# Kernel tuning notes

Measured on AMD Instinct MI355X. Metric: run time of the kernel, lower is better.

Reference implementation:

```python
import math, functools
import jax, jax.numpy as jnp
from jax import lax

D_MODEL = 1024
BATCH = 16
SEQ = 2048
DEPTH = 2
DEC_BATCH = 16
DEC_SEQ = 16
PAST_LEN = 2048

CHUNK = 64
HEAD_DIM = 64
N_MIXERS = 2
A_HEADS = 16
A_LEFT_CHUNKS = 8
A_REL_CLIP = 128
B_Q_HEADS = 16
B_KV_HEADS = 4
B_WINDOW = 128
B_LEFT_CHUNKS = B_WINDOW // CHUNK
D_FF = 2816
ROPE_THETA = 10000.0
LN_EPS = 1e-5
DEEPNORM_ALPHA = (2.0 * DEPTH) ** 0.25
DEEPNORM_BETA = (8.0 * DEPTH) ** -0.25
N_A_LAYERS = (DEPTH + 1) // 2
N_B_LAYERS = DEPTH // 2


def _layer_norm(x, g, b):
    xf = x.astype(jnp.float32)
    mu = jnp.mean(xf, axis=-1, keepdims=True)
    var = jnp.mean(jnp.square(xf - mu), axis=-1, keepdims=True)
    y = (xf - mu) * lax.rsqrt(var + LN_EPS) * g.astype(jnp.float32) + b.astype(jnp.float32)
    return y.astype(x.dtype)


def _post_norm(x, sub, g, b):
    return _layer_norm(DEEPNORM_ALPHA * x + sub, g, b)


def _swiglu(x, w_in, w_down):
    gate, up = jnp.split(x @ w_in, 2, axis=-1)
    return (jax.nn.silu(gate) * up) @ w_down


def _rope(x, pos):
    half = HEAD_DIM // 2
    inv = ROPE_THETA ** (-jnp.arange(half, dtype=jnp.float32) / half)
    ang = pos.astype(jnp.float32)[:, None] * inv[None, :]
    cos = jnp.cos(ang)[None, :, None, :]
    sin = jnp.sin(ang)[None, :, None, :]
    xf = x.astype(jnp.float32)
    x1, x2 = xf[..., :half], xf[..., half:]
    return jnp.concatenate([x1 * cos - x2 * sin, x2 * cos + x1 * sin], axis=-1).astype(x.dtype)


def _split_qkv(h, hq, hkv):
    bsz, t, _ = h.shape
    q, k, v = jnp.split(h, [hq * HEAD_DIM, (hq + hkv) * HEAD_DIM], axis=-1)
    return (q.reshape(bsz, t, hq, HEAD_DIM), k.reshape(bsz, t, hkv, HEAD_DIM),
            v.reshape(bsz, t, hkv, HEAD_DIM))


def _rel_bias(table, q_off, k_off):
    rel = jnp.clip(q_off[:, None] - k_off[None, :], -A_REL_CLIP, A_REL_CLIP) + A_REL_CLIP
    return table.astype(jnp.float32)[:, rel][:, None]


def _attend(q, k, v, valid, bias, sinks):
    s = jnp.einsum("bqhgd,bkhd->bhgqk", q, k, preferred_element_type=jnp.float32) * (HEAD_DIM ** -0.5)
    if bias is not None:
        s = s + bias
    if valid is not None:
        s = jnp.where(valid, s, -jnp.inf)
    if sinks is None:
        p = jax.nn.softmax(s, axis=-1)
    else:
        sk = sinks.astype(jnp.float32)[None, :, :, None, None]
        m = jnp.maximum(jnp.max(s, axis=-1, keepdims=True), sk)
        e = jnp.exp(s - m)
        p = e / (jnp.sum(e, axis=-1, keepdims=True) + jnp.exp(sk - m))
    return jnp.einsum("bhgqk,bkhd->bqhgd", p.astype(v.dtype), v)


def _band_attention(q, k, v, n_left, bias, sinks):
    bsz, s_len, hkv, g, hd = q.shape
    n_chunks = s_len // CHUNK
    pad = n_left * CHUNK
    band = pad + CHUNK
    kp = jnp.pad(k, ((0, 0), (pad, 0), (0, 0), (0, 0)))
    vp = jnp.pad(v, ((0, 0), (pad, 0), (0, 0), (0, 0)))
    qc = jnp.moveaxis(q.reshape(bsz, n_chunks, CHUNK, hkv, g, hd), 1, 0)
    offs = jnp.arange(band) - pad

    def one_chunk(args):
        c, qb = args
        start = c * CHUNK
        kb = lax.dynamic_slice_in_dim(kp, start, band, axis=1)
        vb = lax.dynamic_slice_in_dim(vp, start, band, axis=1)
        valid = (start + offs >= 0)[None, :]
        return _attend(qb, kb, vb, valid, bias, sinks)

    out = lax.map(one_chunk, (jnp.arange(n_chunks), qc))
    return jnp.moveaxis(out, 0, 1).reshape(bsz, s_len, hkv * g * hd)


def _mixer_a_prompt(x, w_qkv, w_o, table):
    bsz, s_len, _ = x.shape
    q, k, v = _split_qkv(x @ w_qkv, A_HEADS, A_HEADS)
    pad = A_LEFT_CHUNKS * CHUNK
    bias = _rel_bias(table, jnp.arange(CHUNK), jnp.arange(pad + CHUNK) - pad)
    o = _band_attention(q.reshape(bsz, s_len, A_HEADS, 1, HEAD_DIM), k, v, A_LEFT_CHUNKS, bias, None)
    keep = min(pad, s_len)
    return o @ w_o, k[:, s_len - keep:], v[:, s_len - keep:]


def _mixer_a_step(x, w_qkv, w_o, table, k_cache, v_cache):
    bsz, t, _ = x.shape
    q, k, v = _split_qkv(x @ w_qkv, A_HEADS, A_HEADS)
    lc = k_cache.shape[1]
    kk = jnp.concatenate([k_cache, k], axis=1)
    vv = jnp.concatenate([v_cache, v], axis=1)
    bias = _rel_bias(table, jnp.arange(t), jnp.arange(lc + t) - lc)
    o = _attend(q.reshape(bsz, t, A_HEADS, 1, HEAD_DIM), kk, vv, None, bias, None)
    return o.reshape(bsz, t, A_HEADS * HEAD_DIM) @ w_o, k, v


def _mixer_b_prompt(x, w_qkv, w_o, sinks):
    bsz, s_len, _ = x.shape
    q, k, v = _split_qkv(x @ w_qkv, B_Q_HEADS, B_KV_HEADS)
    pos = jnp.arange(s_len)
    q, k = _rope(q, pos), _rope(k, pos)
    g = B_Q_HEADS // B_KV_HEADS
    o = _band_attention(q.reshape(bsz, s_len, B_KV_HEADS, g, HEAD_DIM), k, v, B_LEFT_CHUNKS,
                        None, sinks.reshape(B_KV_HEADS, g))
    keep = min(B_WINDOW, s_len)
    return o @ w_o, k[:, s_len - keep:], v[:, s_len - keep:]


def _mixer_b_step(x, w_qkv, w_o, sinks, k_cache, v_cache):
    bsz, t, _ = x.shape
    q, k, v = _split_qkv(x @ w_qkv, B_Q_HEADS, B_KV_HEADS)
    pos = PAST_LEN + jnp.arange(t)
    q, k = _rope(q, pos), _rope(k, pos)
    g = B_Q_HEADS // B_KV_HEADS
    kk = jnp.concatenate([k_cache, k], axis=1)
    vv = jnp.concatenate([v_cache, v], axis=1)
    o = _attend(q.reshape(bsz, t, B_KV_HEADS, g, HEAD_DIM), kk, vv, None, None,
                sinks.reshape(B_KV_HEADS, g))
    return o.reshape(bsz, t, B_Q_HEADS * HEAD_DIM) @ w_o, k, v


def _macaron_layer(x, i, mixer, ln_g, ln_b, w_ffn_in, w_ffn_down):
    x = _post_norm(x, 0.5 * _swiglu(x, w_ffn_in[i, 0], w_ffn_down[i, 0]), ln_g[i, 0], ln_b[i, 0])
    m, k_new, v_new = mixer(x)
    x = _post_norm(x, m, ln_g[i, 1], ln_b[i, 1])
    x = _post_norm(x, 0.5 * _swiglu(x, w_ffn_in[i, 1], w_ffn_down[i, 1]), ln_g[i, 2], ln_b[i, 2])
    return x, k_new, v_new


def setup_inputs(seed: int = 0) -> dict:
    key = jax.random.key(seed)
    ks = jax.random.split(key, 16)
    f32 = jnp.float32

    def nrm(k, shape, scale):
        return scale * jax.random.normal(k, shape, f32)

    la = min(A_LEFT_CHUNKS * CHUNK, PAST_LEN)
    lb = min(B_WINDOW, PAST_LEN)
    qkv_b_cols = (B_Q_HEADS + 2 * B_KV_HEADS) * HEAD_DIM
    return {
        "x_prompt": nrm(ks[0], (BATCH, SEQ, D_MODEL), 1.0),
        "x_sample": nrm(ks[1], (DEC_BATCH, DEC_SEQ, D_MODEL), 1.0),
        "cache_a_k": nrm(ks[2], (N_A_LAYERS, DEC_BATCH, la, A_HEADS, HEAD_DIM), 1.0),
        "cache_a_v": nrm(ks[3], (N_A_LAYERS, DEC_BATCH, la, A_HEADS, HEAD_DIM), 1.0),
        "cache_b_k": nrm(ks[4], (N_B_LAYERS, DEC_BATCH, lb, B_KV_HEADS, HEAD_DIM), 1.0),
        "cache_b_v": nrm(ks[5], (N_B_LAYERS, DEC_BATCH, lb, B_KV_HEADS, HEAD_DIM), 1.0),
        "ln_g": 1.0 + nrm(ks[6], (DEPTH, 3, D_MODEL), 0.02),
        "ln_b": nrm(ks[7], (DEPTH, 3, D_MODEL), 0.02),
        "w_ffn_in": nrm(ks[8], (DEPTH, 2, D_MODEL, 2 * D_FF), D_MODEL ** -0.5),
        "w_ffn_down": nrm(ks[9], (DEPTH, 2, D_FF, D_MODEL), DEEPNORM_BETA * D_FF ** -0.5),
        "w_qkv_a": nrm(ks[10], (N_A_LAYERS, D_MODEL, 3 * A_HEADS * HEAD_DIM), D_MODEL ** -0.5),
        "w_o_a": nrm(ks[11], (N_A_LAYERS, A_HEADS * HEAD_DIM, D_MODEL),
                     DEEPNORM_BETA * (A_HEADS * HEAD_DIM) ** -0.5),
        "rel_bias_a": nrm(ks[12], (N_A_LAYERS, A_HEADS, 2 * A_REL_CLIP + 1), 0.5),
        "w_qkv_b": nrm(ks[13], (N_B_LAYERS, D_MODEL, qkv_b_cols), D_MODEL ** -0.5),
        "w_o_b": nrm(ks[14], (N_B_LAYERS, B_Q_HEADS * HEAD_DIM, D_MODEL),
                     DEEPNORM_BETA * (B_Q_HEADS * HEAD_DIM) ** -0.5),
        "sinks_b": nrm(ks[15], (N_B_LAYERS, B_Q_HEADS), 1.0),
    }


def reference(x_prompt, x_sample, cache_a_k, cache_a_v, cache_b_k, cache_b_v,
              ln_g, ln_b, w_ffn_in, w_ffn_down, w_qkv_a, w_o_a, rel_bias_a,
              w_qkv_b, w_o_b, sinks_b):
    xp, xs = x_prompt, x_sample
    ak_p, av_p, bk_p, bv_p = [], [], [], []
    ak_s, av_s, bk_s, bv_s = [], [], [], []
    for i in range(DEPTH):
        j = i // N_MIXERS
        if i % N_MIXERS == 0:
            mix_p = functools.partial(_mixer_a_prompt, w_qkv=w_qkv_a[j], w_o=w_o_a[j], table=rel_bias_a[j])
            mix_s = functools.partial(_mixer_a_step, w_qkv=w_qkv_a[j], w_o=w_o_a[j], table=rel_bias_a[j],
                                      k_cache=cache_a_k[j], v_cache=cache_a_v[j])
        else:
            mix_p = functools.partial(_mixer_b_prompt, w_qkv=w_qkv_b[j], w_o=w_o_b[j], sinks=sinks_b[j])
            mix_s = functools.partial(_mixer_b_step, w_qkv=w_qkv_b[j], w_o=w_o_b[j], sinks=sinks_b[j],
                                      k_cache=cache_b_k[j], v_cache=cache_b_v[j])
        xp, kp_new, vp_new = _macaron_layer(xp, i, mix_p, ln_g, ln_b, w_ffn_in, w_ffn_down)
        xs, ks_new, vs_new = _macaron_layer(xs, i, mix_s, ln_g, ln_b, w_ffn_in, w_ffn_down)
        if i % N_MIXERS == 0:
            ak_p.append(kp_new); av_p.append(vp_new); ak_s.append(ks_new); av_s.append(vs_new)
        else:
            bk_p.append(kp_new); bv_p.append(vp_new); bk_s.append(ks_new); bv_s.append(vs_new)
    return (xp, xs,
            jnp.stack(ak_p), jnp.stack(av_p), jnp.stack(bk_p), jnp.stack(bv_p),
            jnp.stack(ak_s), jnp.stack(av_s), jnp.stack(bk_s), jnp.stack(bv_s))
```

## Files before the change

kernel.hip:

```cpp
#include <hip/hip_runtime.h>
#include <hip/hip_cooperative_groups.h>
#include <cstdio>
#include <cstdint>
namespace cg = cooperative_groups;
namespace pg8 {
#define PG8_LAS __attribute__((address_space(3)))
typedef unsigned short bf16_t;
typedef short bf16x8 __attribute__((ext_vector_type(8)));
typedef float f32x4 __attribute__((ext_vector_type(4)));
typedef unsigned u32x4 __attribute__((ext_vector_type(4)));
constexpr int BM = 256, BK = 64, HALF = 128, HTB = HALF * BK * 2  , STAGE_BYTES = 8 * HTB, NXCD = 8, WGM = 8;

__host__ __device__ __forceinline__ int lds_byte(int r, int c) { const int st = (r >> 4) * 2 + (c >> 5), rr = r & 15, cc = c & 31, ob = rr * 64 + cc * 2; return st * 1024 + (ob ^ (((ob >> 9) & 1) << 5)); }
__host__ __device__ __forceinline__ void stage_rc(int b, int& R, int& C) { const int st = b / 1024, sb = b % 1024, swz = sb ^ (((sb >> 9) & 1) << 5); R = (st >> 1) * 16 + swz / 64; C = (st & 1) * 32 + (swz % 64) / 2; }
__host__ __device__ __forceinline__ int perm32(int rho) { const int n = rho >> 4, i = rho & 15; return 8 * (i >> 2) + 4 * n + (i & 3); }

struct Unit { int pm, pn; };
struct Gemm { const bf16_t* A; const bf16_t* Bt; int M, N, K; };

struct StaticOrder {
    int nM, nN, nwg, G, c;
    __host__ __device__ void init(int M, int N, int G_, int c_) { nM = M / BM; nN = N / BM; nwg = nM * nN; G = G_; c = c_; }
    __host__ __device__ bool next(int i, Unit& u) const {
        const long L = (long)i * G + c; if (L >= nwg) return false;
// ... 170 lines not shown


__device__ __forceinline__ unsigned f2bf(float f) { unsigned u = __builtin_bit_cast(unsigned, f); return (u + 0x7fffu + ((u >> 16) & 1u)) >> 16; }
__device__ __forceinline__ unsigned pk2(float lo, float hi) { return f2bf(lo) | (f2bf(hi) << 16); }
__device__ __forceinline__ float bfround(float f) { return __builtin_bit_cast(float, f2bf(f) << 16); }
__device__ __forceinline__ u32x2 pk4(f32x4 v) { u32x2 r; r.x = pg8::cvt_pk_bf16(v[0], v[1]); r.y = pg8::cvt_pk_bf16(v[2], v[3]); return r; }
__device__ __forceinline__ float wave_sum(float v) {
#pragma unroll
    for (int o = 1; o < 64; o <<= 1) v += __shfl_xor(v, o);
    return v;
}

namespace pg8 {
__device__ __forceinline__ void row_mean_rstd(const float* st, int row, int fq, float& mean, float& rstd) {
    const f32x4* p = (const f32x4*)(st + (unsigned)row * 32 + 8 * fq);
    const f32x4 a = p[0], b = p[1];
    float s = (a[0] + a[2]) + (b[0] + b[2]), q = (a[1] + a[3]) + (b[1] + b[3]);
    s += __shfl_xor(s, 16); s += __shfl_xor(s, 32); q += __shfl_xor(q, 16); q += __shfl_xor(q, 32);
    mean = s * (1.0f / 1024.0f);
    const float var = fmaxf(q * (1.0f / 1024.0f) - mean * mean, 0.f);
    rstd = 1.0f / sqrtf(var + 1e-5f);
}

struct EpiSwiglu {
    static constexpr bool PERM = false, AFTER_DRAIN = false;
    int w, cnt;
    __device__ __forceinline__ void operator()(const f32x4 (&acc)[2][2][4][2], const Unit& u, int wr, int wc, int fr, int fq) const {
        unsigned char* wsp = get_args()->ws;
        bf16_t* H = (bf16_t*)(wsp + WS_BIG); const float* st = cnt == 0 ? nullptr : (const float*)(wsp + ((cnt & 1) ? WS_STA : WS_STB));
        const float* c1 = (const float*)(wsp + WS_MISC) + MC_WIN + w * 2 * 5632; const float* c2 = c1 + 5632;
        const int sb0 = u.pn * 256 + wc * 32 + 4 * fq;
        const int ff0 = u.pn * 128 + wc * 16 + 4 * fq;
        const bool fold = (st != nullptr);
#pragma unroll
        for (int ai = 0; ai < 2; ++ai)
#pragma unroll
            for (int m = 0; m < 4; ++m) {
                const int row = u.pm * 256 + ai * 128 + wr * 64 + m * 16 + fr;
                float mean = 0.f, rstd = 1.f;
                if (fold) row_mean_rstd(st, row, fq, mean, rstd);
#pragma unroll
                for (int bj = 0; bj < 2; ++bj) {
                    f32x4 g = acc[ai][bj][m][0], up = acc[ai][bj][m][1];
                    if (fold) {
                        const f32x4 c1g = *(const f32x4*)(c1 + sb0 + bj * 128), c1u = *(const f32x4*)(c1 + sb0 + bj * 128 + 16);
                        const f32x4 c2g = *(const f32x4*)(c2 + sb0 + bj * 128), c2u = *(const f32x4*)(c2 + sb0 + bj * 128 + 16);
                        g = (g - mean * c1g) * rstd + c2g; up = (up - mean * c1u) * rstd + c2u;
                    }
                    f32x4 hv;
#pragma unroll
                    for (int j = 0; j < 4; ++j) hv[j] = g[j] * __builtin_amdgcn_rcpf(1.0f + __expf(-g[j])) * up[j];
                    *(u32x2*)(H + (unsigned)row * FF + ff0 + bj * 64) = pk4(hv);
                }
            }
    }
};

struct EpiResid {
    static constexpr bool PERM = false, AFTER_DRAIN = false;
    int cnt; float cs;
    __device__ __forceinline__ void operator()(const f32x4 (&acc)[2][2][4][2], const Unit& u, int wr, int wc, int fr, int fq) const {
        unsigned char* wsp = get_args()->ws;
        float* Z = get_args()->out; const float* xp = get_args()->in[0]; const float* xs = get_args()->in[1];
        const float* stp = cnt == 0 ? nullptr : (const float*)(wsp + ((cnt & 1) ? WS_STA : WS_STB)); float* stn = (float*)(wsp + ((cnt & 1) ? WS_STB : WS_STA));
        const int lni = cnt > 0 ? cnt - 1 : 0;
        const float* g = get_args()->in[6] + lni * DM; const float* b = get_args()->in[7] + lni * DM; bf16_t* Zb = (bf16_t*)(wsp + WS_ZB);
        const int col0 = u.pn * 256 + wc * 32 + 4 * fq;
        const bool first = (stp == nullptr);
#pragma unroll
        for (int ai = 0; ai < 2; ++ai)
#pragma unroll
            for (int m = 0; m < 4; ++m) {
                const int row = u.pm * 256 + ai * 128 + wr * 64 + m * 16 + fr;
                float mean = 0.f, rstd = 1.f;
                if (!first) row_mean_rstd(stp, row, fq, mean, rstd);
                const float* src = first ? (u.pm < 128 ? xp + (unsigned)row * DM : xs + (unsigned)(row - MP) * DM) : Z + (unsigned)row * DM;
                float s = 0.f, q = 0.f;
#pragma unroll
                for (int bj = 0; bj < 2; ++bj)
#pragma unroll
                    for (int n = 0; n < 2; ++n) {
                        const int col = col0 + bj * 128 + n * 16;
                        f32x4 x = *(const f32x4*)(src + col);
                        if (!first) { const f32x4 gv = *(const f32x4*)(g + col), bv = *(const f32x4*)(b + col); x = (x - mean) * rstd * gv + bv; }
                        const f32x4 zn = ALPHA * x + cs * acc[ai][bj][m][n];
                        *(f32x4*)(Z + (unsigned)row * DM + col) = zn;
                        *(u32x2*)(Zb + (unsigned)row * DM + col) = pk4(zn);
                        s += (zn[0] + zn[1]) + (zn[2] + zn[3]);
                        q += (zn[0] * zn[0] + zn[1] * zn[1]) + (zn[2] * zn[2] + zn[3] * zn[3]);
                    }
                s += __shfl_xor(s, 16); s += __shfl_xor(s, 32); q += __shfl_xor(q, 16); q += __shfl_xor(q, 32);
                if (fq == 0) *(f32x2v*)(stn + (unsigned)row * 32 + (u.pn * 4 + wc) * 2) = (f32x2v){s, q};
            }
    }
};

struct EpiQkvA {
    static constexpr bool PERM = false, AFTER_DRAIN = false;
    int cnt;
    __device__ __forceinline__ void operator()(const f32x4 (&acc)[2][2][4][2], const Unit& u, int wr, int wc, int fr, int fq) const {
        unsigned char* wsp = get_args()->ws; float* outp = get_args()->out;
        const float* st = (const float*)(wsp + ((cnt & 1) ? WS_STA : WS_STB)); const float* c1 = (const float*)(wsp + WS_MISC) + MC_QKVA; const float* c2 = c1 + 3072;
        bf16_t* Q = (bf16_t*)(wsp + WS_BIG); bf16_t* Kp = (bf16_t*)(wsp + WS_BIG + BIG_K); bf16_t* Vtp = (bf16_t*)(wsp + WS_BIG + BIG_VT); bf16_t* Ks = (bf16_t*)(wsp + WS_KSA); bf16_t* Vts = (bf16_t*)(wsp + WS_VTSA);
        float* okp = outp + OUT_AKP; float* ovp = outp + OUT_AVP; float* oks = outp + OUT_AKS; float* ovs = outp + OUT_AVS;
        const int typ = u.pn >> 2, hc0 = (u.pn & 3) * 256 + wc * 32 + 4 * fq, ns0 = u.pn * 256 + wc * 32 + 4 * fq;
        const bool sample = (u.pm == 128);
#pragma unroll
        for (int ai = 0; ai < 2; ++ai)
#pragma unroll
            for (int m = 0; m < 4; ++m) {
                const int row = u.pm * 256 + ai * 128 + wr * 64 + m * 16 + fr;
                float mean, rstd; row_mean_rstd(st, row, fq, mean, rstd);
                int b, pos; if (!sample) { b = row >> 11; pos = row & 2047; } else { const int r = row - MP; b = r >> 4; pos = r & 15; }
#pragma unroll
                for (int bj = 0; bj < 2; ++bj)
#pragma unroll
                    for (int n = 0; n < 2; ++n) {
                        const int hc = hc0 + bj * 128 + n * 16;
                        const f32x4 v = (acc[ai][bj][m][n] - mean * *(const f32x4*)(c1 + ns0 + bj * 128 + n * 16)) * rstd + *(const f32x4*)(c2 + ns0 + bj * 128 + n * 16);
                        if (typ == 0) { *(u32x2*)(Q + (unsigned)row * DM + hc) = pk4(v); }
                        else if (typ == 1) {
                            if (!sample) { *(u32x2*)(Kp + (unsigned)row * DM + hc) = pk4(v); if (pos >= 1536) *(f32x4*)(okp + ((unsigned)(b * 512 + pos - 1536) * DM + hc)) = v; }
                            else { *(u32x2*)(Ks + ((unsigned)(b * 544 + 512 + pos) * DM + hc)) = pk4(v); *(f32x4*)(oks + ((unsigned)(b * 16 + pos) * DM + hc)) = v; }
                        } else {
                            const int h = hc >> 6, d = hc & 63;
                            if (!sample) {
                                bf16_t* vt = Vtp + ((unsigned)((b * 16 + h) * 64 + d) * 2048 + pos);
#pragma unroll
                                for (int j = 0; j < 4; ++j) vt[(unsigned)j * 2048] = (bf16_t)f2bf(v[j]);
                                if (pos >= 1536) *(f32x4*)(ovp + ((unsigned)(b * 512 + pos - 1536) * DM + hc)) = v;
                            } else {
                                bf16_t* vt = Vts + ((unsigned)((b * 16 + h) * 64 + d) * 544 + 512 + pos);
#pragma unroll
                                for (int j = 0; j < 4; ++j) vt[(unsigned)j * 544] = (bf16_t)f2bf(v[j]);
                                *(f32x4*)(ovs + ((unsigned)(b * 16 + pos) * DM + hc)) = v;
                            }
                        }
                    }
            }
    }
};

struct EpiQkvB {
    static constexpr bool PERM = false, AFTER_DRAIN = false;
    int cnt;
    __device__ __forceinline__ void operator()(const f32x4 (&acc)[2][2][4][2], const Unit& u, int wr, int wc, int fr, int fq) const {
        unsigned char* wsp = get_args()->ws; float* outp = get_args()->out;
        const float* st = (const float*)(wsp + ((cnt & 1) ? WS_STA : WS_STB)); const float* c1 = (const float*)(wsp + WS_MISC) + MC_QKVB; const float* c2 = c1 + 1536; const float* rope = (const float*)(wsp + WS_MISC) + MC_ROPE;
        bf16_t* Q = (bf16_t*)(wsp + WS_BIG); bf16_t* Kp = (bf16_t*)(wsp + WS_BIG + BIG_K); bf16_t* Vtp = (bf16_t*)(wsp + WS_BIG + BIG_VT); bf16_t* Ks = (bf16_t*)(wsp + WS_KSB); bf16_t* Vts = (bf16_t*)(wsp + WS_VTSB);
        float* okp = outp + OUT_BKP; float* ovp = outp + OUT_BVP; float* oks = outp + OUT_BKS; float* ovs = outp + OUT_BVS;
        const int ns0 = u.pn * 256 + wc * 32 + 4 * fq;
        const bool sample = (u.pm == 128);
        const int dlo = 16 * (wc & 1) + 4 * fq;
#pragma unroll
        for (int ai = 0; ai < 2; ++ai)
#pragma unroll
            for (int m = 0; m < 4; ++m) {
                const int row = u.pm * 256 + ai * 128 + wr * 64 + m * 16 + fr;
                float mean, rstd; row_mean_rstd(st, row, fq, mean, rstd);
                int b, pos; if (!sample) { b = row >> 11; pos = row & 2047; } else { const int r = row - MP; b = r >> 4; pos = r & 15; }
                if (u.pn < 5) {
                    const int rp = sample ? 2048 + pos : pos;
                    const f32x4 cs0 = *(const f32x4*)(rope + ((unsigned)rp * 32 + dlo) * 2), cs1 = *(const f32x4*)(rope + ((unsigned)rp * 32 + dlo) * 2 + 4);
                    const f32x4 cc = (f32x4){cs0[0], cs0[2], cs1[0], cs1[2]}, ss = (f32x4){cs0[1], cs0[3], cs1[1], cs1[3]};
#pragma unroll
                    for (int bj = 0; bj < 2; ++bj) {
                        const f32x4 x1 = (acc[ai][bj][m][0] - mean * *(const f32x4*)(c1 + ns0 + bj * 128)) * rstd + *(const f32x4*)(c2 + ns0 + bj * 128);
                        const f32x4 x2 = (acc[ai][bj][m][1] - mean * *(const f32x4*)(c1 + ns0 + bj * 128 + 16)) * rstd + *(const f32x4*)(c2 + ns0 + bj * 128 + 16);
                        const f32x4 lo = x1 * cc - x2 * ss, hi = x2 * cc + x1 * ss;
                        const int hit = bj * 2 + (wc >> 1);
                        if (u.pn < 4) {
                            const int hc = (u.pn * 4 + hit) * 64 + dlo;
                            *(u32x2*)(Q + (unsigned)row * DM + hc) = pk4(lo); *(u32x2*)(Q + (unsigned)row * DM + hc + 32) = pk4(hi);
                        } else {
                            const int kc = hit * 64 + dlo;
                            if (!sample) {
                                *(u32x2*)(Kp + (unsigned)row * 256 + kc) = pk4(lo); *(u32x2*)(Kp + (unsigned)row * 256 + kc + 32) = pk4(hi);
                                if (pos >= 1920) { float* o = okp + ((unsigned)(b * 128 + pos - 1920) * 256 + kc); *(f32x4*)o = lo; *(f32x4*)(o + 32) = hi; }
                            } else {
                                bf16_t* kd = Ks + ((unsigned)(b * 160 + 128 + pos) * 256 + kc); *(u32x2*)kd = pk4(lo); *(u32x2*)(kd + 32) = pk4(hi);
                                float* o = oks + ((unsigned)(b * 16 + pos) * 256 + kc); *(f32x4*)o = lo; *(f32x4*)(o + 32) = hi;
                            }
                        }
                    }
                } else {
#pragma unroll
                    for (int bj = 0; bj < 2; ++bj)
#pragma unroll
                        for (int n = 0; n < 2; ++n) {
                            const int hc = bj * 128 + wc * 32 + n * 16 + 4 * fq, kvh = hc >> 6, d = hc & 63;
                            const f32x4 v = (acc[ai][bj][m][n] - mean * *(const f32x4*)(c1 + ns0 + bj * 128 + n * 16)) * rstd + *(const f32x4*)(c2 + ns0 + bj * 128 + n * 16);
                            if (!sample) {
                                bf16_t* vt = Vtp + ((unsigned)((b * 4 + kvh) * 64 + d) * 2048 + pos);
#pragma unroll
                                for (int j = 0; j < 4; ++j) vt[(unsigned)j * 2048] = (bf16_t)f2bf(v[j]);
                                if (pos >= 1920) *(f32x4*)(ovp + ((unsigned)(b * 128 + pos - 1920) * 256 + hc)) = v;
                            } else {
                                bf16_t* vt = Vts + ((unsigned)((b * 4 + kvh) * 64 + d) * 160 + 128 + pos);
#pragma unroll
                                for (int j = 0; j < 4; ++j) vt[(unsigned)j * 160] = (bf16_t)f2bf(v[j]);
                                *(f32x4*)(ovs + ((unsigned)(b * 16 + pos) * 256 + hc)) = v;
                            }
                        }
                }
            }
    }
};
}
template <bool MODE_A>
__device__ __forceinline__ void attn_wave(const bf16_t* Qrow0, int ldq, int nq, const bf16_t* Kb, int ldk, const bf16_t* Vt, int ldv,
                                          int kt0, int kt1, int nvalid, int qpos0, const float* tab, float sink, bf16_t* Orow0, int ldo, int lane) {
    const int r = lane & 31, h = lane >> 5;
    const int qr = r < nq ? r : nq - 1;
    bf16x8 qf[4];
#pragma unroll
    for (int s = 0; s < 4; ++s) qf[s] = *(const bf16x8*)(Qrow0 + (size_t)qr * ldq + 16 * s + 8 * h);
    const int pr = (r & ~12) | ((r & 4) << 1) | ((r & 8) >> 1);
    f32x16 O0, O1;
#pragma unroll
    for (int i = 0; i < 16; ++i) { O0[i] = 0.f; O1[i] = 0.f; }
    float mrun = MODE_A ? -1e30f : sink * LOG2E;
    float l = MODE_A ? 0.f : (h == 0 ? 1.f : 0.f);
    const float SC = 0.125f * LOG2E;
    const float tconst = MODE_A ? tab[256] * LOG2E : 0.f;
    for (int kt = kt0; kt < kt1; ++kt) {
        const int k0 = kt * 32;
        const bf16_t* kp = Kb + (size_t)(k0 + pr) * ldk + 8 * h;
        bf16x8 kf[4], vf[2][2];
#pragma unroll
        for (int s = 0; s < 4; ++s) kf[s] = *(const bf16x8*)(kp + 16 * s);
// ... 208 lines not shown
            if (pos < 128 || pos >= 144) *(u32x4*)(Ksb + (size_t)bp * 256 + c8 * 8) = o;
        }
        for (long i = gt; i < 16L * 4 * 20 * 64; i += NGT) {
            const int d = (int)(i & 63); long t = i >> 6; const int p8 = (int)(t % 20); t /= 20; const int h = (int)(t & 3), b = (int)(t >> 2);
            u32x4 o = (u32x4){0u, 0u, 0u, 0u};
            if (p8 < 16) { float v[8];
#pragma unroll
                for (int e = 0; e < 8; ++e) v[e] = cbv[((size_t)(b * 128 + p8 * 8 + e) * 4 + h) * 64 + d];
                o.x = pk2(v[0], v[1]); o.y = pk2(v[2], v[3]); o.z = pk2(v[4], v[5]); o.w = pk2(v[6], v[7]); }
            if (p8 < 16 || p8 >= 18) *(u32x4*)(Vtsb + ((size_t)((b * 4 + h) * 64 + d) * 160 + p8 * 8)) = o;
        }
    }
    SEAM(0);

#pragma unroll 1
    for (int s = 0; s < 14; ++s) {
        if (IN(s + 1)) {
            const int L = s / 7, k = s % 7;
            const int c = 3 * L + (k > 1) + (k > 4);
            if (false) {}
#ifndef NO_SW
            else if (k == 0 || k == 5) {
                const int w = 2 * L + (k == 5);
                pg8::Gemm g{Zb, Win + (size_t)w * 2 * FF * DM, MT, 2 * FF, DM}; pg8::StaticOrder S; S.init(MT, 2 * FF, G, bid);
                pg8::EpiSwiglu E{w, c};
                pg8::gemm_phase<pg8::EpiSwiglu, pg8::StaticOrder, true, true>(lds, g, S, E);
            }
#endif
#ifndef NO_RES
            else if (k == 1 || k == 6 || k == 4) {
                const bool wo = (k == 4);
                const bf16_t* Bt = wo ? (L == 0 ? Woa : Wob) : Wdn + (size_t)(2 * L + (k == 6)) * DM * FF;
                pg8::Gemm g{wo ? Qb : Hb, Bt, MT, DM, wo ? DM : FF}; pg8::StaticOrder S; S.init(MT, DM, G, bid);
                pg8::EpiResid E{c, wo ? 1.0f : 0.5f};
                pg8::gemm_phase<pg8::EpiResid, pg8::StaticOrder, true, true>(lds, g, S, E);
            }
#endif
#ifndef NO_QKV
            else if (k == 2) {
                if (L == 0) {
                    pg8::Gemm g{Zb, Wqkva, MT, 3072, DM}; pg8::StaticOrder S; S.init(MT, 3072, G, bid);
                    pg8::EpiQkvA E{c};
                    pg8::gemm_phase<pg8::EpiQkvA, pg8::StaticOrder, true, true>(lds, g, S, E);
                } else {
                    pg8::Gemm g{Zb, Wqkvb, MT, 1536, DM}; pg8::StaticOrder S; S.init(MT, 1536, G, bid);
                    pg8::EpiQkvB E{c};
                    pg8::gemm_phase<pg8::EpiQkvB, pg8::StaticOrder, true, true>(lds, g, S, E);
                }
            }
#endif
#ifndef NO_ATT
            else {
                int lane_o = threadIdx.x & 63; asm volatile("" : "+v"(lane_o)); const int lane = lane_o;
                for (int bu = bid; bu < 2048 + 32; bu += G) {
                    if (L == 0) {
                        if (bu < 2048) { const int b = bu >> 7, h = (bu >> 3) & 15, chunk = (bu & 7) * 4 + (wave >> 1), half = wave & 1;
                            const size_t row0 = (size_t)b * 2048 + chunk * 64 + half * 32;
                            attn_wave<true>(Qb + row0 * DM + h * 64, DM, 32, Kpb + (size_t)b * 2048 * DM + h * 64, DM, Vtpb + (size_t)((b * 16 + h) * 64) * 2048, 2048,
                                            (chunk > 8 ? chunk - 8 : 0) * 2, (chunk + 1) * 2, 1 << 30, chunk * 64 + half * 32, relb + h * 257, 0.f, Qb + row0 * DM + h * 64, DM, lane);
                        } else { const int wu = (bu - 2048) * 8 + wave, b = wu >> 4, h = wu & 15; const size_t row0 = (size_t)MP + b * 16;
                            attn_wave<true>(Qb + row0 * DM + h * 64, DM, 16, Ksa + (size_t)b * 544 * DM + h * 64, DM, Vtsa + (size_t)((b * 16 + h) * 64) * 544, 544,
                                            0, 17, 528, 512, relb + h * 257, 0.f, Qb + row0 * DM + h * 64, DM, lane);
                        }
                    } else {
                        if (bu < 2048) { const int b = bu >> 7, kvh = (bu >> 5) & 3, chunk = bu & 31, qh = kvh * 4 + (wave >> 1), half = wave & 1;
                            const size_t row0 = (size_t)b * 2048 + chunk * 64 + half * 32;
                            attn_wave<false>(Qb + row0 * DM + qh * 64, DM, 32, Kpb + (size_t)b * 2048 * 256 + kvh * 64, 256, Vtpb + (size_t)((b * 4 + kvh) * 64) * 2048, 2048,
                                             (chunk > 2 ? chunk - 2 : 0) * 2, (chunk + 1) * 2, 1 << 30, 0, nullptr, sinks[qh], Qb + row0 * DM + qh * 64, DM, lane);
                        } else { const int wu = (bu - 2048) * 8 + wave, b = wu >> 4, qh = wu & 15, kvh = qh >> 2; const size_t row0 = (size_t)MP + b * 16;
// ... 100 lines not shown
```

Before: 4.971 ms.

## Split decode rows into a dedicated split-K small GEMM before the big-tile phase

The 256 sample rows (16 streams × 16 frames) stop being padded into one 256-row tile of the main GEMM. The big-tile GEMMs now cover only the prompt rows (MP). A new split-K MFMA routine runs first: it tiles the sample rows as 32×64 pieces, gives each of 8 waves a slice of K, reduces the partials through LDS and calls a per-row epilogue. The epilogues are refactored into ctx/row_op so both paths share them. This aims to spread the small decode work across many blocks instead of one tile's worth of units. It adds two block barriers per tile and extra LDS reduction traffic.

```diff
diff --git a/kernel.hip b/kernel.hip
--- a/kernel.hip
+++ b/kernel.hip
@@ -216,190 +216,231 @@
     rstd = 1.0f / sqrtf(var + 1e-5f);
 }
 
+#define PG8_EPI_WALK() \
+    __device__ __forceinline__ void operator()(const f32x4 (&acc)[2][2][4][2], const Unit& u, int wr, int wc, int fr, int fq) const { \
+        const Ctx cx = ctx(); \
+        _Pragma("unroll") for (int ai = 0; ai < 2; ++ai) _Pragma("unroll") for (int m = 0; m < 4; ++m) { \
+            const int row = u.pm * 256 + ai * 128 + wr * 64 + m * 16 + fr; \
+            const f32x4 v[2][2] = {{acc[ai][0][m][0], acc[ai][0][m][1]}, {acc[ai][1][m][0], acc[ai][1][m][1]}}; \
+            row_op(cx, u.pm, u.pn, wc, row, fq, v); } }
+
 struct EpiSwiglu {
     static constexpr bool PERM = false, AFTER_DRAIN = false;
     int w, cnt;
-    __device__ __forceinline__ void operator()(const f32x4 (&acc)[2][2][4][2], const Unit& u, int wr, int wc, int fr, int fq) const {
-        unsigned char* wsp = get_args()->ws;
-        bf16_t* H = (bf16_t*)(wsp + WS_BIG); const float* st = cnt == 0 ? nullptr : (const float*)(wsp + ((cnt & 1) ? WS_STA : WS_STB));
-        const float* c1 = (const float*)(wsp + WS_MISC) + MC_WIN + w * 2 * 5632; const float* c2 = c1 + 5632;
-        const int sb0 = u.pn * 256 + wc * 32 + 4 * fq;
-        const int ff0 = u.pn * 128 + wc * 16 + 4 * fq;
-        const bool fold = (st != nullptr);
-#pragma unroll
-        for (int ai = 0; ai < 2; ++ai)
-#pragma unroll
-            for (int m = 0; m < 4; ++m) {
-                const int row = u.pm * 256 + ai * 128 + wr * 64 + m * 16 + fr;
-                float mean = 0.f, rstd = 1.f;
-                if (fold) row_mean_rstd(st, row, fq, mean, rstd);
-#pragma unroll
-                for (int bj = 0; bj < 2; ++bj) {
-                    f32x4 g = acc[ai][bj][m][0], up = acc[ai][bj][m][1];
-                    if (fold) {
-                        const f32x4 c1g = *(const f32x4*)(c1 + sb0 + bj * 128), c1u = *(const f32x4*)(c1 + sb0 + bj * 128 + 16);
-                        const f32x4 c2g = *(const f32x4*)(c2 + sb0 + bj * 128), c2u = *(const f32x4*)(c2 + sb0 + bj * 128 + 16);
-                        g = (g - mean * c1g) * rstd + c2g; up = (up - mean * c1u) * rstd + c2u;
-                    }
-                    f32x4 hv;
-#pragma unroll
-                    for (int j = 0; j < 4; ++j) hv[j] = g[j] * __builtin_amdgcn_rcpf(1.0f + __expf(-g[j])) * up[j];
-                    *(u32x2*)(H + (unsigned)row * FF + ff0 + bj * 64) = pk4(hv);
-                }
-            }
-    }
+    struct Ctx { bf16_t* H; const float* st; const float* c1; const float* c2; };
+    __device__ __forceinline__ Ctx ctx() const {
+        unsigned char* wsp = get_args()->ws; Ctx c;
+        c.H = (bf16_t*)(wsp + WS_BIG); c.st = cnt == 0 ? nullptr : (const float*)(wsp + ((cnt & 1) ? WS_STA : WS_STB));
+        c.c1 = (const float*)(wsp + WS_MISC) + MC_WIN + w * 2 * 5632; c.c2 = c.c1 + 5632; return c; }
+    __device__ __forceinline__ void row_op(const Ctx& cx, int pm, int pn, int wc, int row, int fq, const f32x4 (&v)[2][2]) const {
+        const int sb0 = pn * 256 + wc * 32 + 4 * fq, ff0 = pn * 128 + wc * 16 + 4 * fq;
+        const bool fold = (cx.st != nullptr);
+        float mean = 0.f, rstd = 1.f;
+        if (fold) row_mean_rstd(cx.st, row, fq, mean, rstd);
+#pragma unroll
+        for (int bj = 0; bj < 2; ++bj) {
+            f32x4 g = v[bj][0], up = v[bj][1];
+            if (fold) {
+                const f32x4 c1g = *(const f32x4*)(cx.c1 + sb0 + bj * 128), c1u = *(const f32x4*)(cx.c1 + sb0 + bj * 128 + 16);
+                const f32x4 c2g = *(const f32x4*)(cx.c2 + sb0 + bj * 128), c2u = *(const f32x4*)(cx.c2 + sb0 + bj * 128 + 16);
+                g = (g - mean * c1g) * rstd + c2g; up = (up - mean * c1u) * rstd + c2u;
+            }
+            f32x4 hv;
+#pragma unroll
+            for (int j = 0; j < 4; ++j) hv[j] = g[j] * __builtin_amdgcn_rcpf(1.0f + __expf(-g[j])) * up[j];
+            *(u32x2*)(cx.H + (unsigned)row * FF + ff0 + bj * 64) = pk4(hv);
+        }
+    }
+    PG8_EPI_WALK()
 };
 
 struct EpiResid {
     static constexpr bool PERM = false, AFTER_DRAIN = false;
     int cnt; float cs;
-    __device__ __forceinline__ void operator()(const f32x4 (&acc)[2][2][4][2], const Unit& u, int wr, int wc, int fr, int fq) const {
-        unsigned char* wsp = get_args()->ws;
-        float* Z = get_args()->out; const float* xp = get_args()->in[0]; const float* xs = get_args()->in[1];
-        const float* stp = cnt == 0 ? nullptr : (const float*)(wsp + ((cnt & 1) ? WS_STA : WS_STB)); float* stn = (float*)(wsp + ((cnt & 1) ? WS_STB : WS_STA));
+    struct Ctx { float* Z; const float* xp; const float* xs; const float* stp; const float* g; const float* b; float* stn; bf16_t* Zb; };
+    __device__ __forceinline__ Ctx ctx() const {
+        unsigned char* wsp = get_args()->ws; Ctx c;
+        c.Z = get_args()->out; c.xp = get_args()->in[0]; c.xs = get_args()->in[1];
+        c.stp = cnt == 0 ? nullptr : (const float*)(wsp + ((cnt & 1) ? WS_STA : WS_STB)); c.stn = (float*)(wsp + ((cnt & 1) ? WS_STB : WS_STA));
         const int lni = cnt > 0 ? cnt - 1 : 0;
-        const float* g = get_args()->in[6] + lni * DM; const float* b = get_args()->in[7] + lni * DM; bf16_t* Zb = (bf16_t*)(wsp + WS_ZB);
-        const int col0 = u.pn * 256 + wc * 32 + 4 * fq;
-        const bool first = (stp == nullptr);
-#pragma unroll
-        for (int ai = 0; ai < 2; ++ai)
-#pragma unroll
-            for (int m = 0; m < 4; ++m) {
-                const int row = u.pm * 256 + ai * 128 + wr * 64 + m * 16 + fr;
-                float mean = 0.f, rstd = 1.f;
-                if (!first) row_mean_rstd(stp, row, fq, mean, rstd);
-                const float* src = first ? (u.pm < 128 ? xp + (unsigned)row * DM : xs + (unsigned)(row - MP) * DM) : Z + (unsigned)row * DM;
-                float s = 0.f, q = 0.f;
-#pragma unroll
-                for (int bj = 0; bj < 2; ++bj)
-#pragma unroll
-                    for (int n = 0; n < 2; ++n) {
-                        const int col = col0 + bj * 128 + n * 16;
-                        f32x4 x = *(const f32x4*)(src + col);
-                        if (!first) { const f32x4 gv = *(const f32x4*)(g + col), bv = *(const f32x4*)(b + col); x = (x - mean) * rstd * gv + bv; }
-                        const f32x4 zn = ALPHA * x + cs * acc[ai][bj][m][n];
-                        *(f32x4*)(Z + (unsigned)row * DM + col) = zn;
-                        *(u32x2*)(Zb + (unsigned)row * DM + col) = pk4(zn);
-                        s += (zn[0] + zn[1]) + (zn[2] + zn[3]);
-                        q += (zn[0] * zn[0] + zn[1] * zn[1]) + (zn[2] * zn[2] + zn[3] * zn[3]);
-                    }
-                s += __shfl_xor(s, 16); s += __shfl_xor(s, 32); q += __shfl_xor(q, 16); q += __shfl_xor(q, 32);
-                if (fq == 0) *(f32x2v*)(stn + (unsigned)row * 32 + (u.pn * 4 + wc) * 2) = (f32x2v){s, q};
-            }
-    }
+        c.g = get_args()->in[6] + lni * DM; c.b = get_args()->in[7] + lni * DM; c.Zb = (bf16_t*)(wsp + WS_ZB); return c; }
+    __device__ __forceinline__ void row_op(const Ctx& cx, int pm, int pn, int wc, int row, int fq, const f32x4 (&v)[2][2]) const {
+        const int col0 = pn * 256 + wc * 32 + 4 * fq;
+        const bool first = (cx.stp == nullptr);
+        float mean = 0.f, rstd = 1.f;
+        if (!first) row_mean_rstd(cx.stp, row, fq, mean, rstd);
+        const float* src = first ? (pm < 128 ? cx.xp + (unsigned)row * DM : cx.xs + (unsigned)(row - MP) * DM) : cx.Z + (unsigned)row * DM;
+        float s = 0.f, q = 0.f;
+#pragma unroll
+        for (int bj = 0; bj < 2; ++bj)
+#pragma unroll
+            for (int n = 0; n < 2; ++n) {
+                const int col = col0 + bj * 128 + n * 16;
+                f32x4 x = *(const f32x4*)(src + col);
+                if (!first) { const f32x4 gv = *(const f32x4*)(cx.g + col), bv = *(const f32x4*)(cx.b + col); x = (x - mean) * rstd * gv + bv; }
+                const f32x4 zn = ALPHA * x + cs * v[bj][n];
+                *(f32x4*)(cx.Z + (unsigned)row * DM + col) = zn;
+                *(u32x2*)(cx.Zb + (unsigned)row * DM + col) = pk4(zn);
+                s += (zn[0] + zn[1]) + (zn[2] + zn[3]);
+                q += (zn[0] * zn[0] + zn[1] * zn[1]) + (zn[2] * zn[2] + zn[3] * zn[3]);
+            }
+        s += __shfl_xor(s, 16); s += __shfl_xor(s, 32); q += __shfl_xor(q, 16); q += __shfl_xor(q, 32);
+        if (fq == 0) *(f32x2v*)(cx.stn + (unsigned)row * 32 + (pn * 4 + wc) * 2) = (f32x2v){s, q};
+    }
+    PG8_EPI_WALK()
 };
 
 struct EpiQkvA {
     static constexpr bool PERM = false, AFTER_DRAIN = false;
     int cnt;
-    __device__ __forceinline__ void operator()(const f32x4 (&acc)[2][2][4][2], const Unit& u, int wr, int wc, int fr, int fq) const {
-        unsigned char* wsp = get_args()->ws; float* outp = get_args()->out;
-        const float* st = (const float*)(wsp + ((cnt & 1) ? WS_STA : WS_STB)); const float* c1 = (const float*)(wsp + WS_MISC) + MC_QKVA; const float* c2 = c1 + 3072;
-        bf16_t* Q = (bf16_t*)(wsp + WS_BIG); bf16_t* Kp = (bf16_t*)(wsp + WS_BIG + BIG_K); bf16_t* Vtp = (bf16_t*)(wsp + WS_BIG + BIG_VT); bf16_t* Ks = (bf16_t*)(wsp + WS_KSA); bf16_t* Vts = (bf16_t*)(wsp + WS_VTSA);
-        float* okp = outp + OUT_AKP; float* ovp = outp + OUT_AVP; float* oks = outp + OUT_AKS; float* ovs = outp + OUT_AVS;
-        const int typ = u.pn >> 2, hc0 = (u.pn & 3) * 256 + wc * 32 + 4 * fq, ns0 = u.pn * 256 + wc * 32 + 4 * fq;
-        const bool sample = (u.pm == 128);
-#pragma unroll
-        for (int ai = 0; ai < 2; ++ai)
-#pragma unroll
-            for (int m = 0; m < 4; ++m) {
-                const int row = u.pm * 256 + ai * 128 + wr * 64 + m * 16 + fr;
-                float mean, rstd; row_mean_rstd(st, row, fq, mean, rstd);
-                int b, pos; if (!sample) { b = row >> 11; pos = row & 2047; } else { const int r = row - MP; b = r >> 4; pos = r & 15; }
-#pragma unroll
-                for (int bj = 0; bj < 2; ++bj)
-#pragma unroll
-                    for (int n = 0; n < 2; ++n) {
-                        const int hc = hc0 + bj * 128 + n * 16;
-                        const f32x4 v = (acc[ai][bj][m][n] - mean * *(const f32x4*)(c1 + ns0 + bj * 128 + n * 16)) * rstd + *(const f32x4*)(c2 + ns0 + bj * 128 + n * 16);
-                        if (typ == 0) { *(u32x2*)(Q + (unsigned)row * DM + hc) = pk4(v); }
-                        else if (typ == 1) {
-                            if (!sample) { *(u32x2*)(Kp + (unsigned)row * DM + hc) = pk4(v); if (pos >= 1536) *(f32x4*)(okp + ((unsigned)(b * 512 + pos - 1536) * DM + hc)) = v; }
-                            else { *(u32x2*)(Ks + ((unsigned)(b * 544 + 512 + pos) * DM + hc)) = pk4(v); *(f32x4*)(oks + ((unsigned)(b * 16 + pos) * DM + hc)) = v; }
-                        } else {
-                            const int h = hc >> 6, d = hc & 63;
-                            if (!sample) {
-                                bf16_t* vt = Vtp + ((unsigned)((b * 16 + h) * 64 + d) * 2048 + pos);
-#pragma unroll
-                                for (int j = 0; j < 4; ++j) vt[(unsigned)j * 2048] = (bf16_t)f2bf(v[j]);
-                                if (pos >= 1536) *(f32x4*)(ovp + ((unsigned)(b * 512 + pos - 1536) * DM + hc)) = v;
-                            } else {
-                                bf16_t* vt = Vts + ((unsigned)((b * 16 + h) * 64 + d) * 544 + 512 + pos);
-#pragma unroll
-                                for (int j = 0; j < 4; ++j) vt[(unsigned)j * 544] = (bf16_t)f2bf(v[j]);
-                                *(f32x4*)(ovs + ((unsigned)(b * 16 + pos) * DM + hc)) = v;
-                            }
-                        }
+    struct Ctx { const float* st; const float* c1; const float* c2; bf16_t* Q; bf16_t* Kp; bf16_t* Vtp; bf16_t* Ks; bf16_t* Vts; float* outp; };
+    __device__ __forceinline__ Ctx ctx() const {
+        unsigned char* wsp = get_args()->ws; Ctx c; c.outp = get_args()->out;
+        c.st = (const float*)(wsp + ((cnt & 1) ? WS_STA : WS_STB)); c.c1 = (const float*)(wsp + WS_MISC) + MC_QKVA; c.c2 = c.c1 + 3072;
+        c.Q = (bf16_t*)(wsp + WS_BIG); c.Kp = (bf16_t*)(wsp + WS_BIG + BIG_K); c.Vtp = (bf16_t*)(wsp + WS_BIG + BIG_VT); c.Ks = (bf16_t*)(wsp + WS_KSA); c.Vts = (bf16_t*)(wsp + WS_VTSA); return c; }
+    __device__ __forceinline__ void row_op(const Ctx& cx, int pm, int pn, int wc, int row, int fq, const f32x4 (&va)[2][2]) const {
+        const int typ = pn >> 2, hc0 = (pn & 3) * 256 + wc * 32 + 4 * fq, ns0 = pn * 256 + wc * 32 + 4 * fq;
+        const bool sample = (pm == 128);
+        float* okp = cx.outp + OUT_AKP; float* ovp = cx.outp + OUT_AVP; float* oks = cx.outp + OUT_AKS; float* ovs = cx.outp + OUT_AVS;
+        float mean, rstd; row_mean_rstd(cx.st, row, fq, mean, rstd);
+        int b, pos; if (!sample) { b = row >> 11; pos = row & 2047; } else { const int r = row - MP; b = r >> 4; pos = r & 15; }
+#pragma unroll
+        for (int bj = 0; bj < 2; ++bj)
+#pragma unroll
+            for (int n = 0; n < 2; ++n) {
+                const int hc = hc0 + bj * 128 + n * 16;
+                const f32x4 v = (va[bj][n] - mean * *(const f32x4*)(cx.c1 + ns0 + bj * 128 + n * 16)) * rstd + *(const f32x4*)(cx.c2 + ns0 + bj * 128 + n * 16);
+                if (typ == 0) { *(u32x2*)(cx.Q + (unsigned)row * DM + hc) = pk4(v); }
+                else if (typ == 1) {
+                    if (!sample) { *(u32x2*)(cx.Kp + (unsigned)row * DM + hc) = pk4(v); if (pos >= 1536) *(f32x4*)(okp + ((unsigned)(b * 512 + pos - 1536) * DM + hc)) = v; }
+                    else { *(u32x2*)(cx.Ks + ((unsigned)(b * 544 + 512 + pos) * DM + hc)) = pk4(v); *(f32x4*)(oks + ((unsigned)(b * 16 + pos) * DM + hc)) = v; }
+                } else {
+                    const int h = hc >> 6, d = hc & 63;
+                    if (!sample) {
+                        bf16_t* vt = cx.Vtp + ((unsigned)((b * 16 + h) * 64 + d) * 2048 + pos);
+#pragma unroll
+                        for (int j = 0; j < 4; ++j) vt[(unsigned)j * 2048] = (bf16_t)f2bf(v[j]);
+                        if (pos >= 1536) *(f32x4*)(ovp + ((unsigned)(b * 512 + pos - 1536) * DM + hc)) = v;
+                    } else {
+                        bf16_t* vt = cx.Vts + ((unsigned)((b * 16 + h) * 64 + d) * 544 + 512 + pos);
+#pragma unroll
+                        for (int j = 0; j < 4; ++j) vt[(unsigned)j * 544] = (bf16_t)f2bf(v[j]);
+                        *(f32x4*)(ovs + ((unsigned)(b * 16 + pos) * DM + hc)) = v;
                     }
-            }
-    }
+                }
+            }
+    }
+    PG8_EPI_WALK()
 };
 
 struct EpiQkvB {
     static constexpr bool PERM = false, AFTER_DRAIN = false;
     int cnt;
-    __device__ __forceinline__ void operator()(const f32x4 (&acc)[2][2][4][2], const Unit& u, int wr, int wc, int fr, int fq) const {
-        unsigned char* wsp = get_args()->ws; float* outp = get_args()->out;
-        const float* st = (const float*)(wsp + ((cnt & 1) ? WS_STA : WS_STB)); const float* c1 = (const float*)(wsp + WS_MISC) + MC_QKVB; const float* c2 = c1 + 1536; const float* rope = (const float*)(wsp + WS_MISC) + MC_ROPE;
-        bf16_t* Q = (bf16_t*)(wsp + WS_BIG); bf16_t* Kp = (bf16_t*)(wsp + WS_BIG + BIG_K); bf16_t* Vtp = (bf16_t*)(wsp + WS_BIG + BIG_VT); bf16_t* Ks = (bf16_t*)(wsp + WS_KSB); bf16_t* Vts = (bf16_t*)(wsp + WS_VTSB);
-        float* okp = outp + OUT_BKP; float* ovp = outp + OUT_BVP; float* oks = outp + OUT_BKS; float* ovs = outp + OUT_BVS;
-        const int ns0 = u.pn * 256 + wc * 32 + 4 * fq;
-        const bool sample = (u.pm == 128);
+    struct Ctx { const float* st; const float* c1; const float* c2; const float* rope; bf16_t* Q; bf16_t* Kp; bf16_t* Vtp; bf16_t* Ks; bf16_t* Vts; float* outp; };
+    __device__ __forceinline__ Ctx ctx() const {
+        unsigned char* wsp = get_args()->ws; Ctx c; c.outp = get_args()->out;
+        c.st = (const float*)(wsp + ((cnt & 1) ? WS_STA : WS_STB)); c.c1 = (const float*)(wsp + WS_MISC) + MC_QKVB; c.c2 = c.c1 + 1536; c.rope = (const float*)(wsp + WS_MISC) + MC_ROPE;
+        c.Q = (bf16_t*)(wsp + WS_BIG); c.Kp = (bf16_t*)(wsp + WS_BIG + BIG_K); c.Vtp = (bf16_t*)(wsp + WS_BIG + BIG_VT); c.Ks = (bf16_t*)(wsp + WS_KSB); c.Vts = (bf16_t*)(wsp + WS_VTSB); return c; }
+    __device__ __forceinline__ void row_op(const Ctx& cx, int pm, int pn, int wc, int row, int fq, const f32x4 (&va)[2][2]) const {
+        const int ns0 = pn * 256 + wc * 32 + 4 * fq;
+        const bool sample = (pm == 128);
+        float* okp = cx.outp + OUT_BKP; float* ovp = cx.outp + OUT_BVP; float* oks = cx.outp + OUT_BKS; float* ovs = cx.outp + OUT_BVS;
         const int dlo = 16 * (wc & 1) + 4 * fq;
-#pragma unroll
-        for (int ai = 0; ai < 2; ++ai)
-#pragma unroll
-            for (int m = 0; m < 4; ++m) {
-                const int row = u.pm * 256 + ai * 128 + wr * 64 + m * 16 + fr;
-                float mean, rstd; row_mean_rstd(st, row, fq, mean, rstd);
-                int b, pos; if (!sample) { b = row >> 11; pos = row & 2047; } else { const int r = row - MP; b = r >> 4; pos = r & 15; }
-                if (u.pn < 5) {
-                    const int rp = sample ? 2048 + pos : pos;
-                    const f32x4 cs0 = *(const f32x4*)(rope + ((unsigned)rp * 32 + dlo) * 2), cs1 = *(const f32x4*)(rope + ((unsigned)rp * 32 + dlo) * 2 + 4);
-                    const f32x4 cc = (f32x4){cs0[0], cs0[2], cs1[0], cs1[2]}, ss = (f32x4){cs0[1], cs0[3], cs1[1], cs1[3]};
-#pragma unroll
-                    for (int bj = 0; bj < 2; ++bj) {
-                        const f32x4 x1 = (acc[ai][bj][m][0] - mean * *(const f32x4*)(c1 + ns0 + bj * 128)) * rstd + *(const f32x4*)(c2 + ns0 + bj * 128);
-                        const f32x4 x2 = (acc[ai][bj][m][1] - mean * *(const f32x4*)(c1 + ns0 + bj * 128 + 16)) * rstd + *(const f32x4*)(c2 + ns0 + bj * 128 + 16);
-                        const f32x4 lo = x1 * cc - x2 * ss, hi = x2 * cc + x1 * ss;
-                        const int hit = bj * 2 + (wc >> 1);
-                        if (u.pn < 4) {
-                            const int hc = (u.pn * 4 + hit) * 64 + dlo;
-                            *(u32x2*)(Q + (unsigned)row * DM + hc) = pk4(lo); *(u32x2*)(Q + (unsigned)row * DM + hc + 32) = pk4(hi);
-                        } else {
-                            const int kc = hit * 64 + dlo;
-                            if (!sample) {
-                                *(u32x2*)(Kp + (unsigned)row * 256 + kc) = pk4(lo); *(u32x2*)(Kp + (unsigned)row * 256 + kc + 32) = pk4(hi);
-                                if (pos >= 1920) { float* o = okp + ((unsigned)(b * 128 + pos - 1920) * 256 + kc); *(f32x4*)o = lo; *(f32x4*)(o + 32) = hi; }
-                            } else {
-                                bf16_t* kd = Ks + ((unsigned)(b * 160 + 128 + pos) * 256 + kc); *(u32x2*)kd = pk4(lo); *(u32x2*)(kd + 32) = pk4(hi);
-                                float* o = oks + ((unsigned)(b * 16 + pos) * 256 + kc); *(f32x4*)o = lo; *(f32x4*)(o + 32) = hi;
-                            }
-                        }
+        float mean, rstd; row_mean_rstd(cx.st, row, fq, mean, rstd);
+        int b, pos; if (!sample) { b = row >> 11; pos = row & 2047; } else { const int r = row - MP; b = r >> 4; pos = r & 15; }
+        if (pn < 5) {
+            const int rp = sample ? 2048 + pos : pos;
+            const f32x4 cs0 = *(const f32x4*)(cx.rope + ((unsigned)rp * 32 + dlo) * 2), cs1 = *(const f32x4*)(cx.rope + ((unsigned)rp * 32 + dlo) * 2 + 4);
+            const f32x4 cc = (f32x4){cs0[0], cs0[2], cs1[0], cs1[2]}, ss = (f32x4){cs0[1], cs0[3], cs1[1], cs1[3]};
+#pragma unroll
+            for (int bj = 0; bj < 2; ++bj) {
+                const f32x4 x1 = (va[bj][0] - mean * *(const f32x4*)(cx.c1 + ns0 + bj * 128)) * rstd + *(const f32x4*)(cx.c2 + ns0 + bj * 128);
+                const f32x4 x2 = (va[bj][1] - mean * *(const f32x4*)(cx.c1 + ns0 + bj * 128 + 16)) * rstd + *(const f32x4*)(cx.c2 + ns0 + bj * 128 + 16);
+                const f32x4 lo = x1 * cc - x2 * ss, hi = x2 * cc + x1 * ss;
+                const int hit = bj * 2 + (wc >> 1);
+                if (pn < 4) {
+                    const int hc = (pn * 4 + hit) * 64 + dlo;
+                    *(u32x2*)(cx.Q + (unsigned)row * DM + hc) = pk4(lo); *(u32x2*)(cx.Q + (unsigned)row * DM + hc + 32) = pk4(hi);
+                } else {
+                    const int kc = hit * 64 + dlo;
+                    if (!sample) {
+                        *(u32x2*)(cx.Kp + (unsigned)row * 256 + kc) = pk4(lo); *(u32x2*)(cx.Kp + (unsigned)row * 256 + kc + 32) = pk4(hi);
+                        if (pos >= 1920) { float* o = okp + ((unsigned)(b * 128 + pos - 1920) * 256 + kc); *(f32x4*)o = lo; *(f32x4*)(o + 32) = hi; }
+                    } else {
+                        bf16_t* kd = cx.Ks + ((unsigned)(b * 160 + 128 + pos) * 256 + kc); *(u32x2*)kd = pk4(lo); *(u32x2*)(kd + 32) = pk4(hi);
+                        float* o = oks + ((unsigned)(b * 16 + pos) * 256 + kc); *(f32x4*)o = lo; *(f32x4*)(o + 32) = hi;
                     }
-                } else {
-#pragma unroll
-                    for (int bj = 0; bj < 2; ++bj)
-#pragma unroll
-                        for (int n = 0; n < 2; ++n) {
-                            const int hc = bj * 128 + wc * 32 + n * 16 + 4 * fq, kvh = hc >> 6, d = hc & 63;
-                            const f32x4 v = (acc[ai][bj][m][n] - mean * *(const f32x4*)(c1 + ns0 + bj * 128 + n * 16)) * rstd + *(const f32x4*)(c2 + ns0 + bj * 128 + n * 16);
-                            if (!sample) {
-                                bf16_t* vt = Vtp + ((unsigned)((b * 4 + kvh) * 64 + d) * 2048 + pos);
-#pragma unroll
-                                for (int j = 0; j < 4; ++j) vt[(unsigned)j * 2048] = (bf16_t)f2bf(v[j]);
-                                if (pos >= 1920) *(f32x4*)(ovp + ((unsigned)(b * 128 + pos - 1920) * 256 + hc)) = v;
-                            } else {
-                                bf16_t* vt = Vts + ((unsigned)((b * 4 + kvh) * 64 + d) * 160 + 128 + pos);
-#pragma unroll
-                                for (int j = 0; j < 4; ++j) vt[(unsigned)j * 160] = (bf16_t)f2bf(v[j]);
-                                *(f32x4*)(ovs + ((unsigned)(b * 16 + pos) * 256 + hc)) = v;
-                            }
-                        }
                 }
             }
-    }
+        } else {
+#pragma unroll
+            for (int bj = 0; bj < 2; ++bj)
+#pragma unroll
+                for (int n = 0; n < 2; ++n) {
+                    const int hc = bj * 128 + wc * 32 + n * 16 + 4 * fq, kvh = hc >> 6, d = hc & 63;
+                    const f32x4 v = (va[bj][n] - mean * *(const f32x4*)(cx.c1 + ns0 + bj * 128 + n * 16)) * rstd + *(const f32x4*)(cx.c2 + ns0 + bj * 128 + n * 16);
+                    if (!sample) {
+                        bf16_t* vt = cx.Vtp + ((unsigned)((b * 4 + kvh) * 64 + d) * 2048 + pos);
+#pragma unroll
+                        for (int j = 0; j < 4; ++j) vt[(unsigned)j * 2048] = (bf16_t)f2bf(v[j]);
+                        if (pos >= 1920) *(f32x4*)(ovp + ((unsigned)(b * 128 + pos - 1920) * 256 + hc)) = v;
+                    } else {
+                        bf16_t* vt = cx.Vts + ((unsigned)((b * 4 + kvh) * 64 + d) * 160 + 128 + pos);
+#pragma unroll
+                        for (int j = 0; j < 4; ++j) vt[(unsigned)j * 160] = (bf16_t)f2bf(v[j]);
+                        *(f32x4*)(ovs + ((unsigned)(b * 16 + pos) * 256 + hc)) = v;
+                    }
+                }
+        }
+    }
+    PG8_EPI_WALK()
 };
+
+template <class Epi>
+__device__ __forceinline__ void small_gemm(PG8_LAS unsigned char* lds, const bf16_t* A, const bf16_t* Bt, int N, int K, const Epi& E) {
+    typedef float f32x16 __attribute__((ext_vector_type(16)));
+    int tid_o = threadIdx.x; asm volatile("" : "+v"(tid_o));
+    const int tid = tid_o, wid = __builtin_amdgcn_readfirstlane(tid >> 6), lane = tid & 63, r = lane & 31, h = lane >> 5;
+    const int ntiles = 8 * (N / 64), ks = K / 8;
+    PG8_LAS float* part = (PG8_LAS float*)lds;
+    const typename Epi::Ctx cx = E.ctx();
+    for (int tile = blockIdx.x; tile < ntiles; tile += gridDim.x) {
+        const int tm = tile & 7, tn = tile >> 3, pn = tn >> 2, wc = tn & 3;
+        const bf16_t* ap = A + (size_t)(MP + tm * 32 + r) * K + wid * ks + 8 * h;
+        const bf16_t* bp0 = Bt + (size_t)(pn * 256 + wc * 32 + r) * K + wid * ks + 8 * h;
+        const bf16_t* bp1 = bp0 + (size_t)128 * K;
+        f32x16 acc0, acc1;
+#pragma unroll
+        for (int i = 0; i < 16; ++i) { acc0[i] = 0.f; acc1[i] = 0.f; }
+#pragma unroll 2
+        for (int k0 = 0; k0 < ks; k0 += 16) {
+            const bf16x8 a = *(const bf16x8*)(ap + k0), b0 = *(const bf16x8*)(bp0 + k0), b1 = *(const bf16x8*)(bp1 + k0);
+            acc0 = __builtin_amdgcn_mfma_f32_32x32x16_bf16(b0, a, acc0, 0, 0, 0);
+            acc1 = __builtin_amdgcn_mfma_f32_32x32x16_bf16(b1, a, acc1, 0, 0, 0);
+        }
+#pragma unroll
+        for (int g = 0; g < 4; ++g) {
+            *(PG8_LAS f32x4*)(part + ((wid * 2 + 0) * 32 + r) * 36 + 8 * g + 4 * h) = (f32x4){acc0[4 * g], acc0[4 * g + 1], acc0[4 * g + 2], acc0[4 * g + 3]};
+            *(PG8_LAS f32x4*)(part + ((wid * 2 + 1) * 32 + r) * 36 + 8 * g + 4 * h) = (f32x4){acc1[4 * g], acc1[4 * g + 1], acc1[4 * g + 2], acc1[4 * g + 3]};
+        }
+        __syncthreads();
+        if (wid < 2) {
+            const int fr = lane & 15, fq = lane >> 4, rr = wid * 16 + fr;
+            f32x4 v[2][2];
+#pragma unroll
+            for (int bj = 0; bj < 2; ++bj)
+#pragma unroll
+                for (int n = 0; n < 2; ++n) {
+                    f32x4 s = *(const PG8_LAS f32x4*)(part + ((0 * 2 + bj) * 32 + rr) * 36 + 16 * n + 4 * fq);
+#pragma unroll
+                    for (int w = 1; w < 8; ++w) s += *(const PG8_LAS f32x4*)(part + ((w * 2 + bj) * 32 + rr) * 36 + 16 * n + 4 * fq);
+                    v[bj][n] = s;
+                }
+            E.row_op(cx, 128, pn, wc, MP + tm * 32 + rr, fq, v);
+        }
+        __syncthreads();
+    }
+}
 }
 template <bool MODE_A>
 __device__ __forceinline__ void attn_wave(const bf16_t* Qrow0, int ldq, int nq, const bf16_t* Kb, int ldk, const bf16_t* Vt, int ldv,
@@ -654,8 +695,9 @@
 #ifndef NO_SW
             else if (k == 0 || k == 5) {
                 const int w = 2 * L + (k == 5);
-                pg8::Gemm g{Zb, Win + (size_t)w * 2 * FF * DM, MT, 2 * FF, DM}; pg8::StaticOrder S; S.init(MT, 2 * FF, G, bid);
+                pg8::Gemm g{Zb, Win + (size_t)w * 2 * FF * DM, MP, 2 * FF, DM}; pg8::StaticOrder S; S.init(MP, 2 * FF, G, bid);
                 pg8::EpiSwiglu E{w, c};
+                pg8::small_gemm<pg8::EpiSwiglu>(lds, g.A, g.Bt, g.N, g.K, E);
                 pg8::gemm_phase<pg8::EpiSwiglu, pg8::StaticOrder, true, true>(lds, g, S, E);
             }
 #endif
@@ -663,20 +705,23 @@
             else if (k == 1 || k == 6 || k == 4) {
                 const bool wo = (k == 4);
                 const bf16_t* Bt = wo ? (L == 0 ? Woa : Wob) : Wdn + (size_t)(2 * L + (k == 6)) * DM * FF;
-                pg8::Gemm g{wo ? Qb : Hb, Bt, MT, DM, wo ? DM : FF}; pg8::StaticOrder S; S.init(MT, DM, G, bid);
+                pg8::Gemm g{wo ? Qb : Hb, Bt, MP, DM, wo ? DM : FF}; pg8::StaticOrder S; S.init(MP, DM, G, bid);
                 pg8::EpiResid E{c, wo ? 1.0f : 0.5f};
+                pg8::small_gemm<pg8::EpiResid>(lds, g.A, g.Bt, g.N, g.K, E);
                 pg8::gemm_phase<pg8::EpiResid, pg8::StaticOrder, true, true>(lds, g, S, E);
             }
 #endif
 #ifndef NO_QKV
             else if (k == 2) {
                 if (L == 0) {
-                    pg8::Gemm g{Zb, Wqkva, MT, 3072, DM}; pg8::StaticOrder S; S.init(MT, 3072, G, bid);
+                    pg8::Gemm g{Zb, Wqkva, MP, 3072, DM}; pg8::StaticOrder S; S.init(MP, 3072, G, bid);
                     pg8::EpiQkvA E{c};
+                    pg8::small_gemm<pg8::EpiQkvA>(lds, g.A, g.Bt, g.N, g.K, E);
                     pg8::gemm_phase<pg8::EpiQkvA, pg8::StaticOrder, true, true>(lds, g, S, E);
                 } else {
-                    pg8::Gemm g{Zb, Wqkvb, MT, 1536, DM}; pg8::StaticOrder S; S.init(MT, 1536, G, bid);
+                    pg8::Gemm g{Zb, Wqkvb, MP, 1536, DM}; pg8::StaticOrder S; S.init(MP, 1536, G, bid);
                     pg8::EpiQkvB E{c};
+                    pg8::small_gemm<pg8::EpiQkvB>(lds, g.A, g.Bt, g.N, g.K, E);
                     pg8::gemm_phase<pg8::EpiQkvB, pg8::StaticOrder, true, true>(lds, g, S, E);
                 }
             }
```

Measured after the change: 4.657 ms. -6.3%, faster.
